# Performance work log

Hardware: AMD Instinct MI355X
Metric: run time of the kernel (lower is better)

## Reference

```python
import math
import jax, jax.numpy as jnp
from jax import lax

D_MODEL = 1024
BATCH = 4
SEQ = 8192
DEPTH = 2

GRID_W = 64
CTX_LEN = 256
N_BRANCH = 4
BRANCH_WIDTH = 256
POOL_WIDTH = 256
POOL_GROUPS = 4
POOL_GROUP_DIM = POOL_WIDTH // POOL_GROUPS
POOL_WINDOWS = (2, 4, 8, 16)
NA_HEADS = 4
NA_HEAD_DIM = 64
NA_WIDTH = NA_HEADS * NA_HEAD_DIM
NA_ROWS = 8
NA_COLS = 16
DIFF_HEADS = 4
DIFF_HEAD_DIM = 32
DIFF_QK_WIDTH = DIFF_HEADS * 2 * DIFF_HEAD_DIM
DIFF_V_WIDTH = DIFF_HEADS * 2 * DIFF_HEAD_DIM
MLA_HEADS = 4
MLA_NOPE_DIM = 64
MLA_ROPE_DIM = 32
MLA_V_DIM = 64
MLA_Q_RANK = 256
MLA_KV_RANK = 128
FFN_HIDDEN = 2816
N_ADA = 9
ROPE_BASE = 10000.0
Q_BLOCK = 128
NORM_EPS = 1e-6
NEG_INF = -1e30
MIX_SPLITS = (POOL_WIDTH, NA_WIDTH, NA_WIDTH, NA_WIDTH, DIFF_QK_WIDTH, DIFF_QK_WIDTH, DIFF_V_WIDTH, MLA_Q_RANK, MLA_KV_RANK, MLA_ROPE_DIM, N_BRANCH * D_MODEL)
MIX_IN_WIDTH = sum(MIX_SPLITS)


def rmsnorm(x, g):
    xf = x.astype(jnp.float32)
    y = xf * lax.rsqrt(jnp.mean(xf * xf, axis=-1, keepdims=True) + NORM_EPS)
    return (y * g.astype(jnp.float32)).astype(x.dtype)


def modulate(xn, shift, scale):
    return xn * (1 + scale) + shift


def swiglu(x, w_in, w_out):
    a, b = jnp.split(x @ w_in, 2, axis=-1)
    return (jax.nn.silu(a) * b) @ w_out


def split_heads(t, h):
    b, n, _ = t.shape
    return t.reshape(b, n, h, -1).transpose(0, 2, 1, 3)


def merge_heads(t):
    b, h, n, d = t.shape
    return t.transpose(0, 2, 1, 3).reshape(b, n, h * d)


def split_mix(proj):
    points, acc = [], 0
    for w in MIX_SPLITS[:-1]:
        acc += w
        points.append(acc)
    return jnp.split(proj, points, axis=-1)


def rope_tables(n, rot_dim):
    t = jnp.arange(n, dtype=jnp.int32)
    pos = jnp.stack([t // GRID_W, t % GRID_W], axis=0).astype(jnp.float32)
    half = rot_dim // 2
    inv = ROPE_BASE ** (-jnp.arange(0, half, 2, dtype=jnp.float32) / half)
    ang = pos[:, :, None] * inv
    return jnp.cos(ang), jnp.sin(ang)


def apply_axial_rope(x, cos, sin):
    half = x.shape[-1] // 2
    quarter = half // 2
    outs = []
    for a in range(2):
        xa = x[..., a * half:(a + 1) * half].astype(jnp.float32)
        x1, x2 = xa[..., :quarter], xa[..., quarter:]
        outs.append(x1 * cos[a] - x2 * sin[a])
        outs.append(x1 * sin[a] + x2 * cos[a])
    return jnp.concatenate(outs, axis=-1).astype(x.dtype)


def sweep_query_blocks(fn, q, axis):
    n = q.shape[axis]
    nb = n // Q_BLOCK
    qb = q.reshape(q.shape[:axis] + (nb, Q_BLOCK) + q.shape[axis + 1:])
    qb = jnp.moveaxis(qb, axis, 0)
    out = lax.map(fn, qb)
    out = jnp.moveaxis(out, 0, 2)
    return out.reshape(out.shape[:2] + (n, out.shape[-1]))


def softmax_attend(q, k, v, scale):
    s = jnp.einsum('bhqd,bhkd->bhqk', q, k).astype(jnp.float32) * scale
    p = jax.nn.softmax(s, axis=-1).astype(v.dtype)
    return jnp.einsum('bhqk,bhkd->bhqd', p, v)


def centred_mean_minus_self(u, w):
    n = u.shape[1]
    cs = jnp.cumsum(u.astype(jnp.float32), axis=1)
    cs = jnp.pad(cs, ((0, 0), (1, 0), (0, 0)))
    i = jnp.arange(n)
    lo = jnp.clip(i - w // 2, 0, n)
    hi = jnp.clip(i - w // 2 + w, 0, n)
    cnt = (hi - lo).astype(jnp.float32)
    mean = (cs[:, hi] - cs[:, lo]) / cnt[None, :, None]
    return mean.astype(u.dtype) - u


def pool_mixer(u, w_grp, scale):
    b, n, _ = u.shape
    ug = u.reshape(b, n, POOL_GROUPS, POOL_GROUP_DIM)
    pooled = jnp.stack([centred_mean_minus_self(ug[:, :, g], w) for g, w in enumerate(POOL_WINDOWS)], axis=2)
    y = jnp.einsum('bngc,gce->bnge', pooled, w_grp).reshape(b, n, POOL_WIDTH)
    return y * scale


def neighbourhood_attention(q, k, v, kc, vc, rpb):
    b, h, n, dh = q.shape
    rows = n // GRID_W
    kr = min(NA_ROWS, rows)
    scale = dh ** -0.5
    r = jnp.arange(rows)
    key_rows = jnp.clip(r - kr // 2, 0, rows - kr)[:, None] + jnp.arange(kr)[None, :]
    j = jnp.arange(GRID_W)
    col_start = jnp.clip(j - NA_COLS // 2, 0, GRID_W - NA_COLS)
    col_ok = (j[None, :] >= col_start[:, None]) & (j[None, :] < col_start[:, None] + NA_COLS)
    dr = key_rows - r[:, None]
    dc = jnp.clip(j[None, :] - j[:, None] + NA_COLS - 1, 0, 2 * NA_COLS - 2)
    bias = jnp.take(rpb[:, dr + NA_ROWS - 1], dc, axis=-1).astype(jnp.float32)
    bias = jnp.where(col_ok, bias, NEG_INF).transpose(0, 1, 3, 2, 4)
    qg = q.reshape(b, h, rows, GRID_W, dh)
    kg = k.reshape(b, h, rows, GRID_W, dh)[:, :, key_rows]
    vg = v.reshape(b, h, rows, GRID_W, dh)[:, :, key_rows]
    s_loc = jnp.einsum('bhrqd,bhrikd->bhrqik', qg, kg).astype(jnp.float32) * scale + bias[None]
    s_ctx = jnp.einsum('bhrqd,bhld->bhrql', qg, kc).astype(jnp.float32) * scale
    n_loc = kr * GRID_W
    s = jnp.concatenate([s_loc.reshape(b, h, rows, GRID_W, n_loc), s_ctx], axis=-1)
    p = jax.nn.softmax(s, axis=-1).astype(v.dtype)
    p_loc = p[..., :n_loc].reshape(b, h, rows, GRID_W, kr, GRID_W)
    out = jnp.einsum('bhrqik,bhrikd->bhrqd', p_loc, vg) + jnp.einsum('bhrql,bhld->bhrqd', p[..., n_loc:], vc)
    return out.reshape(b, h, n, dh)


def diff_heads(t):
    b, n, _ = t.shape
    return t.reshape(b, n, DIFF_HEADS, 2, DIFF_HEAD_DIM).transpose(0, 2, 3, 1, 4)


def diff_attend(q, k, v, lam):
    s = jnp.einsum('bhcqd,bhckd->bhcqk', q, k).astype(jnp.float32) * DIFF_HEAD_DIM ** -0.5
    p = jax.nn.softmax(s, axis=-1)
    w = (p[:, :, 0] - lam * p[:, :, 1]).astype(v.dtype)
    return jnp.einsum('bhqk,bhke->bhqe', w, v)


def mla_project(qa, kva, kr, lp, rope):
    q = split_heads(rmsnorm(qa, lp['mla_q_norm_g']) @ lp['mla_w_qb'], MLA_HEADS)
    kv = split_heads(rmsnorm(kva, lp['mla_kv_norm_g']) @ lp['mla_w_kvb'], MLA_HEADS)
    q_nope, q_rope = q[..., :MLA_NOPE_DIM], q[..., MLA_NOPE_DIM:]
    k_nope, v = kv[..., :MLA_NOPE_DIM], kv[..., MLA_NOPE_DIM:]
    kr = kr[:, None]
    if rope is not None:
        q_rope = apply_axial_rope(q_rope, *rope)
        kr = apply_axial_rope(kr, *rope)
    q = jnp.concatenate([q_nope, q_rope], axis=-1)
    k = jnp.concatenate([k_nope, jnp.broadcast_to(kr, k_nope.shape[:-1] + (MLA_ROPE_DIM,))], axis=-1)
    return q, k, v


def merge_branches(ys, gate, w_branch, w_out):
    b, n, _ = gate.shape
    g = jax.nn.sigmoid(gate).reshape(b, n, N_BRANCH, D_MODEL)
    merged = g[:, :, 0] * (ys[0] @ w_branch[0])
    for i in range(1, N_BRANCH):
        merged = merged + g[:, :, i] * (ys[i] @ w_branch[i])
    return merged @ w_out


def token_mixing(u, uc, lp, lam_init, rope_diff, rope_mla, ctx_out):
    (a_pool, a_nq, a_nk, a_nv, a_dq, a_dk, a_dv, a_mq, a_mkv, a_mkr, a_gate) = split_mix(u @ lp['mix_w_in'])
    (c_pool, c_nq, c_nk, c_nv, c_dq, c_dk, c_dv, c_mq, c_mkv, c_mkr, c_gate) = split_mix(uc @ lp['mix_w_in'])
    y_pool = pool_mixer(a_pool, lp['pool_w'], lp['pool_scale'])
    nk_c, nv_c = split_heads(c_nk, NA_HEADS), split_heads(c_nv, NA_HEADS)
    y_na = merge_heads(neighbourhood_attention(split_heads(a_nq, NA_HEADS), split_heads(a_nk, NA_HEADS), split_heads(a_nv, NA_HEADS), nk_c, nv_c, lp['na_rpb']))
    dl = lp['diff_lambda'].astype(jnp.float32)
    lam = jnp.exp(jnp.sum(dl[0] * dl[1])) - jnp.exp(jnp.sum(dl[2] * dl[3])) + lam_init
    dq = apply_axial_rope(diff_heads(a_dq), *rope_diff)
    dk = apply_axial_rope(diff_heads(a_dk), *rope_diff)
    dv = split_heads(a_dv, DIFF_HEADS)
    dq_c, dk_c, dv_c = diff_heads(c_dq), diff_heads(c_dk), split_heads(c_dv, DIFF_HEADS)
    dk_all = jnp.concatenate([dk, dk_c], axis=3)
    dv_all = jnp.concatenate([dv, dv_c], axis=2)
    d_out = sweep_query_blocks(lambda qb: diff_attend(qb, dk_all, dv_all, lam), dq, axis=3)
    def diff_post(o):
        return merge_heads(rmsnorm(o, lp['diff_subln_g']) * (1.0 - lam_init))
    y_diff = diff_post(d_out)
    mla_scale = (MLA_NOPE_DIM + MLA_ROPE_DIM) ** -0.5
    mq, mk, mv = mla_project(a_mq, a_mkv, a_mkr, lp, rope_mla)
    mq_c, mk_c, mv_c = mla_project(c_mq, c_mkv, c_mkr, lp, None)
    mk_all = jnp.concatenate([mk, mk_c], axis=2)
    mv_all = jnp.concatenate([mv, mv_c], axis=2)
    y_mla = merge_heads(sweep_query_blocks(lambda qb: softmax_attend(qb, mk_all, mv_all, mla_scale), mq, axis=2))
    y = merge_branches([y_pool, y_na, y_diff, y_mla], a_gate, lp['branch_w_out'], lp['mix_w_out'])
    if not ctx_out:
        return y, None
    yc_pool = pool_mixer(c_pool, lp['pool_w'], lp['pool_scale'])
    yc_na = merge_heads(softmax_attend(split_heads(c_nq, NA_HEADS), nk_c, nv_c, NA_HEAD_DIM ** -0.5))
    yc_diff = diff_post(diff_attend(dq_c, dk_c, dv_c, lam))
    yc_mla = merge_heads(softmax_attend(mq_c, mk_c, mv_c, mla_scale))
    yc = merge_branches([yc_pool, yc_na, yc_diff, yc_mla], c_gate, lp['branch_w_out'], lp['mix_w_out'])
    return y, yc


def trunk_layer(h, hc, ada_lat, ada_ctx, lp, lam_init, rope_diff, rope_mla, ctx_out):
    m = jnp.split(ada_lat[:, None, :], N_ADA, axis=-1)
    mc = jnp.split(ada_ctx[None, :], N_ADA, axis=-1)

    def ffn_update(t, mod, sub, ffn_idx):
        tn = modulate(rmsnorm(t, lp['norm_g'][sub]), mod[3 * sub], mod[3 * sub + 1])
        return t + 0.5 * mod[3 * sub + 2] * swiglu(tn, lp['ffn_w_in'][ffn_idx], lp['ffn_w_out'][ffn_idx])

    h = ffn_update(h, m, 0, 0)
    hc = ffn_update(hc, mc, 0, 0)
    u = modulate(rmsnorm(h, lp['norm_g'][1]), m[3], m[4])
    uc = modulate(rmsnorm(hc, lp['norm_g'][1]), mc[3], mc[4])
    y, yc = token_mixing(u, uc, lp, lam_init, rope_diff, rope_mla, ctx_out)
    h = h + m[5] * y
    h = ffn_update(h, m, 2, 1)
    if ctx_out:
        hc = hc + mc[5] * yc
        hc = ffn_update(hc, mc, 2, 1)
    return h, hc


def setup_inputs(seed: int = 0) -> dict:
    key = jax.random.key(seed)
# ... rest of the reference not shown
```

## Files before the change

kernel.hip:

```cpp
#include <hip/hip_runtime.h>
#include <hip/hip_cooperative_groups.h>
#include <cstdio>
namespace cg = cooperative_groups;

#define LAS __attribute__((address_space(3)))
typedef unsigned short bf16_t;
typedef short bf16x8 __attribute__((ext_vector_type(8)));
typedef short s16x4 __attribute__((ext_vector_type(4)));
typedef float f32x4 __attribute__((ext_vector_type(4)));
typedef float f32x16 __attribute__((ext_vector_type(16)));
typedef unsigned u32x4 __attribute__((ext_vector_type(4)));
typedef unsigned u32x2 __attribute__((ext_vector_type(2)));

#ifndef PROBE_Q
#define PROBE_Q (-1)
#endif
#ifndef N_LAUNCH_MODE
#define N_LAUNCH_MODE 1
#endif

constexpr int RL = 32768, RA = 33792, FH = 2816;
constexpr int PJW = 2304;
constexpr int C_NQ = 256, C_NK = 512, C_NV = 768, C_DQ = 1024, C_DK = 1280, C_DV = 1536, C_MQ = 1792, C_MKV = 2048, C_MKR = 2176;
constexpr float LOG2E = 1.4426950408889634f;
// ... 582 lines not shown
            float s0 = 0.f, s1 = 0.f, s2 = 0.f, s3 = 0.f;
#pragma unroll
            for (int i = 0; i < 16; ++i) {
                const int off = i - 8, tt = t + off; const bool ok = (off >= -hw) && (off < hw) && (tt >= 0) && (tt < n);
                const u32x2 v = *(const u32x2*)(PJ + (size_t)(sbase + (ok ? tt : t)) * PJW + 4 * lane); const float wg = ok ? 1.0f : 0.0f;
                s0 += wg * bf_lo(v.x); s1 += wg * bf_hi(v.x); s2 += wg * bf_lo(v.y); s3 += wg * bf_hi(v.y); }
            const float ic = 1.0f / (float)(hi - lo); const u32x2 sv = *(const u32x2*)(prow + 4 * lane);
            u32x2 w; w.x = cvt_pk_bf16(s0 * ic - bf_lo(sv.x), s1 * ic - bf_hi(sv.x)); w.y = cvt_pk_bf16(s2 * ic - bf_lo(sv.y), s3 * ic - bf_hi(sv.y));
            *(u32x2*)(YB + (size_t)row * 1024 + 4 * lane) = w;
        }
        {
            const u32x2 q = *(const u32x2*)(prow + C_MQ + 4 * lane); const unsigned kv = *(const unsigned*)(prow + C_MKV + 2 * lane);
            float sq = bf_lo(q.x) * bf_lo(q.x) + bf_hi(q.x) * bf_hi(q.x) + bf_lo(q.y) * bf_lo(q.y) + bf_hi(q.y) * bf_hi(q.y);
            float sk = bf_lo(kv) * bf_lo(kv) + bf_hi(kv) * bf_hi(kv);
            sq = wave_sum(sq); sk = wave_sum(sk);
            if (lane == 0) { RSTD[row * 2] = rsqrtf(sq * (1.0f / 256.0f) + NEPS); RSTD[row * 2 + 1] = rsqrtf(sk * (1.0f / 128.0f) + NEPS); }
        }
        if (lane < 34) {
            const bool iskr = lane >= 32; const int a = lane & 1;
            bf16_t* ep = iskr ? prow + C_MKR + a * 16 : prow + ((lane >> 4) ? C_DK : C_DQ) + ((lane >> 1) & 7) * 32 + a * 16;
            const u32x4 e0 = *(const u32x4*)ep, e1 = *(const u32x4*)(ep + 8);
            float x1[8], x2[8];
            x1[0] = bf_lo(e0.x); x1[1] = bf_hi(e0.x); x1[2] = bf_lo(e0.y); x1[3] = bf_hi(e0.y); x1[4] = bf_lo(e0.z); x1[5] = bf_hi(e0.z); x1[6] = bf_lo(e0.w); x1[7] = bf_hi(e0.w);
            x2[0] = bf_lo(e1.x); x2[1] = bf_hi(e1.x); x2[2] = bf_lo(e1.y); x2[3] = bf_hi(e1.y); x2[4] = bf_lo(e1.z); x2[5] = bf_hi(e1.z); x2[6] = bf_lo(e1.w); x2[7] = bf_hi(e1.w);
            if (lat) { const int pos = a ? (t & 63) : (t >> 6);
#pragma unroll
                for (int i = 0; i < 8; ++i) { const float2 cs = RT[pos * 8 + i]; const float o1 = x1[i] * cs.x - x2[i] * cs.y, o2 = x1[i] * cs.y + x2[i] * cs.x; x1[i] = o1; x2[i] = o2; } }
            u32x4 w0, w1; w0.x = cvt_pk_bf16(x1[0], x1[1]); w0.y = cvt_pk_bf16(x1[2], x1[3]); w0.z = cvt_pk_bf16(x1[4], x1[5]); w0.w = cvt_pk_bf16(x1[6], x1[7]);
            w1.x = cvt_pk_bf16(x2[0], x2[1]); w1.y = cvt_pk_bf16(x2[2], x2[3]); w1.z = cvt_pk_bf16(x2[4], x2[5]); w1.w = cvt_pk_bf16(x2[6], x2[7]);
            if (iskr) {
#pragma unroll
                for (int hh = 0; hh < 4; ++hh) { bf16_t* kp = MK + (size_t)row * 384 + hh * 96 + 64 + a * 16; *(u32x4*)kp = w0; *(u32x4*)(kp + 8) = w1; }
            } else if (lat) { *(u32x4*)ep = w0; *(u32x4*)(ep + 8) = w1; }
        }
    }
}

#define MFMA32(a, b, c) __builtin_amdgcn_mfma_f32_32x32x16_bf16((a), (b), (c), 0, 0, 0)
typedef float f32x2 __attribute__((ext_vector_type(2)));
template <int MODE>
__device__ __forceinline__ void attn_item(PK p, int l, LAS unsigned char* lds, int b, int h, int qb, bool ctxq, float lam, float lam_init) {
    constexpr int NCOMP = (MODE == 1) ? 2 : 1, NKS = (MODE == 0) ? 4 : ((MODE == 1) ? 2 : 6), KW = NCOMP * NKS * 16, KCH = KW / 8, KSTR = KW * 2 + 16, VSTR = 192;
    constexpr int KBUF = 64 * KSTR, VBUF = 64 * VSTR, BUFSZ = KBUF + VBUF, BIAS_OFF = 3 * BUFSZ;
    constexpr bool STAG = (MODE != 0);
    const int tid = opaque_tid(), w = tid >> 6, lane = tid & 63, g = lane >> 5, l32 = lane & 31;
    unsigned char* ws = p->ws;
    const bf16_t* PJ = (const bf16_t*)(ws + OFF_B);
    const bf16_t *Qp, *Kp, *Vp; int ldq, ldk, ldv, outoff; float scale;
    if (MODE == 0) { Qp = PJ + C_NQ + 64 * h; Kp = PJ + C_NK + 64 * h; Vp = PJ + C_NV + 64 * h; ldq = ldk = ldv = PJW; outoff = 256 + 64 * h; scale = 0.125f; }
    else if (MODE == 1) { Qp = PJ + C_DQ + 64 * h; Kp = PJ + C_DK + 64 * h; Vp = PJ + C_DV + 64 * h; ldq = ldk = ldv = PJW; outoff = 512 + 64 * h; scale = 0.17677669529663687f; }
    else { Qp = (const bf16_t*)(ws + OFF_D) + 96 * h; Kp = (const bf16_t*)(ws + OFF_MK) + 96 * h; Vp = (const bf16_t*)(ws + OFF_MV) + 64 * h; ldq = ldk = 384; ldv = 256; outoff = 768 + 64 * h; scale = 0.10206207261596575f; }
    const float cs = scale * LOG2E;
    int qrow0, loc0, nloc;
    if (ctxq) { qrow0 = RL + b * 256; loc0 = 0; nloc = 0; }
    else { qrow0 = b * 8192 + qb * 256;
        if (MODE == 0) { const int r0 = qb * 4; loc0 = clampi(r0 - 4, 0, 120); nloc = clampi(r0 - 1, 0, 120) + 8 - loc0; } else { loc0 = 0; nloc = 128; } }
    const int nt = nloc + 4;
    const bool nabias = (MODE == 0) && !ctxq;
    constexpr bool PIPE = (MODE == 2);
    const bool late = STAG && !PIPE && (w >= 4);
    const int rw = qb * 4 + (w >> 1), sw = clampi(rw - 4, 0, 120);
    const int jq = 32 * (w & 1) + l32, cst = clampi(jq - 8, 0, 48);
    if (nabias && tid < 465) ((LAS float*)(lds + BIAS_OFF))[tid] = p->na_rpb[(size_t)(l * 4 + h) * 465 + tid] * LOG2E;

    const size_t qrow = (size_t)qrow0 + 32 * w + l32;
    bf16x8 qf[NCOMP * NKS];
#pragma unroll
    for (int i = 0; i < NCOMP * NKS; ++i) {
        const u32x4 raw = *(const u32x4*)(Qp + qrow * ldq + 16 * i + 8 * g);
        u32x4 sc4; sc4.x = cvt_pk_bf16(bf_lo(raw.x) * cs, bf_hi(raw.x) * cs); sc4.y = cvt_pk_bf16(bf_lo(raw.y) * cs, bf_hi(raw.y) * cs);
        sc4.z = cvt_pk_bf16(bf_lo(raw.z) * cs, bf_hi(raw.z) * cs); sc4.w = cvt_pk_bf16(bf_lo(raw.w) * cs, bf_hi(raw.w) * cs);
        qf[i] = __builtin_bit_cast(bf16x8, sc4);
    }

    const int kr0 = tid / KCH, kc0 = tid % KCH, kr1 = (tid + 512) / KCH, kc1 = (tid + 512) % KCH, vr = tid >> 3, vc = tid & 7;
    const bool hask1 = (KCH == 12) && (tid < 256);
    u32x4 rk0, rk1 = (u32x4){0u, 0u, 0u, 0u}, rv;
#define TILE_ROW(t) ((t) < nloc ? (b * 8192 + 64 * (loc0 + (t))) : (RL + b * 256 + 64 * ((t) - nloc)))
#define LOAD_TILE(t) do { const size_t _tb = (size_t)TILE_ROW(t); rk0 = *(const u32x4*)(Kp + (_tb + kr0) * ldk + kc0 * 8); \
        if (hask1) rk1 = *(const u32x4*)(Kp + (_tb + kr1) * ldk + kc1 * 8); rv = *(const u32x4*)(Vp + (_tb + vr) * ldv + vc * 8); } while (0)
#define STORE_TILE(buf) do { LAS unsigned char* _kb = lds + (buf) * BUFSZ; *(LAS u32x4*)(_kb + kr0 * KSTR + kc0 * 16) = rk0; \
        if (hask1) *(LAS u32x4*)(_kb + kr1 * KSTR + kc1 * 16) = rk1; *(LAS u32x4*)(_kb + KBUF + vr * VSTR + vc * 16) = rv; } while (0)

    float mrun[NCOMP], lsum[NCOMP]; f32x16 O[NCOMP][2];
#pragma unroll
    for (int c = 0; c < NCOMP; ++c) { mrun[c] = -1e30f; lsum[c] = 0.f;
#pragma unroll
        for (int dt = 0; dt < 2; ++dt)
#pragma unroll
            for (int r = 0; r < 16; ++r) O[c][dt][r] = 0.f; }
    bf16x8 P[NCOMP][2][2];
#pragma unroll
    for (int c = 0; c < NCOMP; ++c)
#pragma unroll
        for (int kt = 0; kt < 2; ++kt)
#pragma unroll
            for (int s2 = 0; s2 < 2; ++s2) P[c][kt][s2] = (bf16x8){0, 0, 0, 0, 0, 0, 0, 0};

    LOAD_TILE(0); STORE_TILE(0); __syncthreads();
    const int koff = l32 * KSTR + g * 16;
    const int i16 = lane & 15, tq = i16 >> 2, tp = i16 & 3, blk = (lane >> 4) & 1;
    const int voff = (4 * g + tq) * VSTR + (16 * blk + 4 * tp) * 2;
#define PV_TILE(buf) do { LAS unsigned char* _vb = lds + (buf) * BUFSZ + KBUF + voff; \
        _Pragma("unroll") for (int kt = 0; kt < 2; ++kt) { bf16x8 vf[2][2]; \
            _Pragma("unroll") for (int s2 = 0; s2 < 2; ++s2) _Pragma("unroll") for (int dt = 0; dt < 2; ++dt) { LAS unsigned char* vp = _vb + (32 * kt + 16 * s2) * VSTR + dt * 64; \
                const s16x4 lo = __builtin_amdgcn_ds_read_tr16_b64_v4i16((LAS s16x4*)vp); const s16x4 hi = __builtin_amdgcn_ds_read_tr16_b64_v4i16((LAS s16x4*)(vp + 8 * VSTR)); \
                vf[s2][dt] = __builtin_shufflevector(lo, hi, 0, 1, 2, 3, 4, 5, 6, 7); } \
            __builtin_amdgcn_s_setprio(1); \
            _Pragma("unroll") for (int s2 = 0; s2 < 2; ++s2) _Pragma("unroll") for (int dt = 0; dt < 2; ++dt) _Pragma("unroll") for (int c = 0; c < NCOMP; ++c) O[c][dt] = MFMA32(vf[s2][dt], P[c][kt][s2], O[c][dt]); \
            __builtin_amdgcn_s_setprio(0); } } while (0)

#define PV_TILE_C(buf, cc) do { LAS unsigned char* _vb = lds + (buf) * BUFSZ + KBUF + voff; \
        _Pragma("unroll") for (int kt = 0; kt < 2; ++kt) { bf16x8 vf[2][2]; \
            _Pragma("unroll") for (int s2 = 0; s2 < 2; ++s2) _Pragma("unroll") for (int dt = 0; dt < 2; ++dt) { LAS unsigned char* vp = _vb + (32 * kt + 16 * s2) * VSTR + dt * 64; \
                const s16x4 lo = __builtin_amdgcn_ds_read_tr16_b64_v4i16((LAS s16x4*)vp); const s16x4 hi = __builtin_amdgcn_ds_read_tr16_b64_v4i16((LAS s16x4*)(vp + 8 * VSTR)); \
                vf[s2][dt] = __builtin_shufflevector(lo, hi, 0, 1, 2, 3, 4, 5, 6, 7); } \
            __builtin_amdgcn_s_setprio(1); \
            _Pragma("unroll") for (int s2 = 0; s2 < 2; ++s2) _Pragma("unroll") for (int dt = 0; dt < 2; ++dt) O[cc][dt] = MFMA32(vf[s2][dt], P[cc][kt][s2], O[cc][dt]); \
            __builtin_amdgcn_s_setprio(0); } } while (0)
    bf16x8 Pold[NCOMP][2][2];
#pragma unroll
    for (int c = 0; c < NCOMP; ++c)
#pragma unroll
        for (int kt = 0; kt < 2; ++kt)
#pragma unroll
            for (int s2 = 0; s2 < 2; ++s2) Pold[c][kt][s2] = (bf16x8){0, 0, 0, 0, 0, 0, 0, 0};
#define PV_TILE_OLD(buf) do { LAS unsigned char* _vb = lds + (buf) * BUFSZ + KBUF + voff; \
        _Pragma("unroll") for (int kt = 0; kt < 2; ++kt) { bf16x8 vf[2][2]; \
            _Pragma("unroll") for (int s2 = 0; s2 < 2; ++s2) _Pragma("unroll") for (int dt = 0; dt < 2; ++dt) { LAS unsigned char* vp = _vb + (32 * kt + 16 * s2) * VSTR + dt * 64; \
                const s16x4 lo = __builtin_amdgcn_ds_read_tr16_b64_v4i16((LAS s16x4*)vp); const s16x4 hi = __builtin_amdgcn_ds_read_tr16_b64_v4i16((LAS s16x4*)(vp + 8 * VSTR)); \
                vf[s2][dt] = __builtin_shufflevector(lo, hi, 0, 1, 2, 3, 4, 5, 6, 7); } \
            _Pragma("unroll") for (int s2 = 0; s2 < 2; ++s2) _Pragma("unroll") for (int dt = 0; dt < 2; ++dt) _Pragma("unroll") for (int c = 0; c < NCOMP; ++c) O[c][dt] = MFMA32(vf[s2][dt], Pold[c][kt][s2], O[c][dt]); } } while (0)
    bool pend = false, zref = false; int pbuf = 0, cbuf = 0;
    for (int t = 0; t < nt; ++t) {
        const bool more = (t + 1 < nt);
        if (more) LOAD_TILE(t + 1);
        bool active = true; int krow = 0;
        if (nabias && t < nloc) { krow = loc0 + t; active = (krow >= sw) && (krow < sw + 8); }
        bool slow = (MODE == 0) || (t == 0);
        if (active) {
          again:
            LAS unsigned char* Kb = lds + cbuf * BUFSZ + koff;
            f32x16 S[NCOMP][2];
#pragma unroll
            for (int c = 0; c < NCOMP; ++c)
#pragma unroll
                for (int kt = 0; kt < 2; ++kt) {
                    bf16x8 kf[NKS];
#pragma unroll
                    for (int ks = 0; ks < NKS; ++ks) kf[ks] = *(const LAS bf16x8*)(Kb + kt * 32 * KSTR + (c * NKS + ks) * 32);
#pragma unroll
                    for (int r = 0; r < 16; ++r) S[c][kt][r] = 0.f;
                    __builtin_amdgcn_s_setprio(1);
#pragma unroll
                    for (int ks = 0; ks < NKS; ++ks) S[c][kt] = MFMA32(kf[ks], qf[c * NKS + ks], S[c][kt]);
                    __builtin_amdgcn_s_setprio(0);
                }
            if (STAG && late && pend) { PV_TILE(pbuf); pend = false; }
            float mxc[NCOMP], mnw[NCOMP];
            if (!slow) {
#pragma unroll
                for (int c = 0; c < NCOMP; ++c) mnw[c] = mrun[c];
            } else {
#pragma unroll
            for (int c = 0; c < NCOMP; ++c) {
                float mx = -1e30f;
                if (nabias && t < nloc) {
                    const LAS float* bt = (const LAS float*)(lds + BIAS_OFF) + (krow - rw + 7) * 31;
#pragma unroll
                    for (int kt = 0; kt < 2; ++kt)
#pragma unroll
                        for (int r = 0; r < 16; ++r) { const int jk = 32 * kt + (r & 3) + 8 * (r >> 2) + 4 * g; const bool ok = (jk >= cst) && (jk < cst + 16);
                            const float bv = bt[clampi(jk - jq + 15, 0, 30)]; const float xv = ok ? (S[c][kt][r] + bv) : -1e30f; S[c][kt][r] = xv; mx = fmaxf(mx, xv); }
                } else {
#pragma unroll
                    for (int kt = 0; kt < 2; ++kt)
#pragma unroll
                        for (int r = 0; r < 16; r += 2) mx = fmaxf(fmaxf(mx, S[c][kt][r]), S[c][kt][r + 1]);
                }
                mxc[c] = mx;
            }
#pragma unroll
            for (int c = 0; c < NCOMP; ++c) mxc[c] = fmaxf(mxc[c], shflx(mxc[c], 32));
            bool grow = false;
#pragma unroll
            for (int c = 0; c < NCOMP; ++c) { mnw[c] = fmaxf(mrun[c], mxc[c]); grow = grow || (mnw[c] > mrun[c]); }
            if (MODE != 0) {
                bool big = false;
#pragma unroll
                for (int c = 0; c < NCOMP; ++c) big = big || !(fabsf(mnw[c]) < 40.0f);
                zref = (t == 0) && !__any(big);
                if (zref) {
#pragma unroll
                    for (int c = 0; c < NCOMP; ++c) mnw[c] = 0.0f; }
            }
            if (__any(grow)) {
#pragma unroll
                for (int c = 0; c < NCOMP; ++c) { const float alpha = fast_exp2(mrun[c] - mnw[c]); lsum[c] *= alpha;
#pragma unroll
                    for (int dt = 0; dt < 2; ++dt) O[c][dt] *= alpha;
                    mrun[c] = mnw[c]; }
            }
            }
            if (!zref) {
#pragma unroll
            for (int c = 0; c < NCOMP; ++c) { const f32x2 m2 = (f32x2){mnw[c], mnw[c]};
#pragma unroll
                for (int kt = 0; kt < 2; ++kt)
#pragma unroll
                    for (int r = 0; r < 16; r += 2) { const f32x2 d = (f32x2){S[c][kt][r], S[c][kt][r + 1]} - m2; S[c][kt][r] = d.x; S[c][kt][r + 1] = d.y; } }
            }
            if (PIPE) PV_TILE_OLD(pbuf);
#pragma unroll
            for (int c = 0; c < NCOMP; ++c)
#pragma unroll
                for (int kt = 0; kt < 2; ++kt)
#pragma unroll
                    for (int r = 0; r < 16; ++r) S[c][kt][r] = fast_exp2(S[c][kt][r]);
#pragma unroll
            for (int c = 0; c < NCOMP; ++c) { f32x2 rs2 = (f32x2){0.f, 0.f};
#pragma unroll
                for (int kt = 0; kt < 2; ++kt)
#pragma unroll
                    for (int s2 = 0; s2 < 2; ++s2) { u32x4 pk;
#pragma unroll
                        for (int e = 0; e < 4; ++e) { const f32x2 ev = (f32x2){S[c][kt][8 * s2 + 2 * e], S[c][kt][8 * s2 + 2 * e + 1]}; rs2 += ev; pk[e] = cvt_pk_bf16(ev.x, ev.y); }
                        P[c][kt][s2] = __builtin_bit_cast(bf16x8, pk); }
                mxc[c] = rs2.x + rs2.y; }
            if (PIPE) {
                __builtin_amdgcn_sched_group_barrier(0x100, 16, 0);
#pragma unroll
                for (int i = 0; i < 8; ++i) { __builtin_amdgcn_sched_group_barrier(0x008, 1, 0); __builtin_amdgcn_sched_group_barrier(0x400, 4, 0); __builtin_amdgcn_sched_group_barrier(0x002, 4, 0); }
            }
            if (!slow) { bool bad = false;
#pragma unroll
                for (int c = 0; c < NCOMP; ++c) bad = bad || !(mxc[c] < 1.0e18f);
                if (__any(bad)) { slow = true;
                    if (PIPE) {
#pragma unroll
                        for (int c = 0; c < NCOMP; ++c)
#pragma unroll
                            for (int kt = 0; kt < 2; ++kt)
#pragma unroll
                                for (int s2 = 0; s2 < 2; ++s2) Pold[c][kt][s2] = (bf16x8){0, 0, 0, 0, 0, 0, 0, 0}; }
                    goto again; } }
#pragma unroll
            for (int c = 0; c < NCOMP; ++c) lsum[c] += mxc[c];
            if (PIPE) {
#pragma unroll
                for (int c = 0; c < NCOMP; ++c)
#pragma unroll
                    for (int kt = 0; kt < 2; ++kt)
#pragma unroll
                        for (int s2 = 0; s2 < 2; ++s2) Pold[c][kt][s2] = P[c][kt][s2];
                pbuf = cbuf;
            } else {
            if (!(STAG && late)) PV_TILE(cbuf);
            if (STAG && late) { pend = true; pbuf = cbuf; }
            }
        }
        const int nbuf = (cbuf == 2) ? 0 : cbuf + 1;
        if (more) STORE_TILE(nbuf);
        __syncthreads();
        cbuf = nbuf;
    }
    if (STAG && late && pend) PV_TILE(pbuf);
    if (PIPE) PV_TILE_OLD(pbuf);
#undef PV_TILE_OLD
#undef PV_TILE
#undef PV_TILE_C
#undef TILE_ROW
#undef LOAD_TILE
#undef STORE_TILE
    float inv[NCOMP];
#pragma unroll
    for (int c = 0; c < NCOMP; ++c) { const float lt = lsum[c] + shflx(lsum[c], 32); inv[c] = 1.0f / lt; }
    bf16_t* op = (bf16_t*)(ws + OFF_A) + qrow * 1024 + outoff;
    if (MODE == 1) {
        const float li1 = lam * inv[NCOMP - 1]; float ss = 0.f;
#pragma unroll
        for (int dt = 0; dt < 2; ++dt)
#pragma unroll
            for (int r = 0; r < 16; ++r) { const float o = O[0][dt][r] * inv[0] - li1 * O[NCOMP - 1][dt][r]; O[0][dt][r] = o; ss += o * o; }
        ss += shflx(ss, 32);
        const float rstd = rsqrtf(ss * (1.0f / 64.0f) + NEPS) * (1.0f - lam_init);
        const float* sg = p->diff_subln_g + l * 64;
#pragma unroll
        for (int dt = 0; dt < 2; ++dt)
#pragma unroll
            for (int rq = 0; rq < 4; ++rq) { const int dv = 32 * dt + 8 * rq + 4 * g; const f32x4 gg = *(const f32x4*)(sg + dv);
                u32x2 wv; wv.x = cvt_pk_bf16(O[0][dt][4 * rq] * rstd * gg[0], O[0][dt][4 * rq + 1] * rstd * gg[1]); wv.y = cvt_pk_bf16(O[0][dt][4 * rq + 2] * rstd * gg[2], O[0][dt][4 * rq + 3] * rstd * gg[3]);
                *(u32x2*)(op + dv) = wv; }
    } else {
#pragma unroll
        for (int dt = 0; dt < 2; ++dt)
#pragma unroll
            for (int rq = 0; rq < 4; ++rq) { const int dv = 32 * dt + 8 * rq + 4 * g;
                u32x2 wv; wv.x = cvt_pk_bf16(O[0][dt][4 * rq] * inv[0], O[0][dt][4 * rq + 1] * inv[0]); wv.y = cvt_pk_bf16(O[0][dt][4 * rq + 2] * inv[0], O[0][dt][4 * rq + 3] * inv[0]);
                *(u32x2*)(op + dv) = wv; }
    }
    __syncthreads();
}

__device__ void attn_phase(PK p, int l, LAS unsigned char* lds) {
    const float lam_init = (l == 0) ? 0.2f : 0.35550906759502f;
    const float* dl = p->diff_lambda + l * 128;
    float d01 = 0.f, d23 = 0.f;
    for (int i = 0; i < 32; ++i) { d01 += dl[i] * dl[32 + i]; d23 += dl[64 + i] * dl[96 + i]; }
    const float lam = expf(d01) - expf(d23) + lam_init;
    const int nItems = 1536 + (l == 0 ? 48 : 0);
    for (int it = opaque_bid(); it < nItems; it += opaque_gdim()) {
        if (it < 1536) {
            const int ty = it >> 9, idx = it & 511, bh = ((idx & 7) << 1) | (idx >> 8), b = bh >> 2, h = bh & 3, qb = (idx >> 3) & 31;
            if (ty == 0) attn_item<1>(p, l, lds, b, h, qb, false, lam, lam_init);
            else if (ty == 1) attn_item<2>(p, l, lds, b, h, qb, false, lam, lam_init);
            else attn_item<0>(p, l, lds, b, h, qb, false, lam, lam_init);
        } else {
            const int idx = it - 1536, ty = idx >> 4, b = (idx >> 2) & 3, h = idx & 3;
            if (ty == 0) attn_item<1>(p, l, lds, b, h, 0, true, lam, lam_init);
            else if (ty == 1) attn_item<2>(p, l, lds, b, h, 0, true, lam, lam_init);
            else attn_item<0>(p, l, lds, b, h, 0, true, lam, lam_init);
        }
    }
}

constexpr int PH_PER_LAYER = 14, N_PHASES = 2 * PH_PER_LAYER + 1;

__device__ __forceinline__ void run_phase(PK p, int ph, LAS unsigned char* lds, float rcoef) {
    unsigned char* ws = p->ws;
    pg8::StaticOrder S;
    if (ph == N_PHASES - 1) { final_norm_phase(p->out, p->final_norm_g); return; }
    int l = ph / PH_PER_LAYER; const int q = ph % PH_PER_LAYER;
#define OPQL asm volatile("" : "+s"(l))
#define HC ((float*)(ws + OFF_HC))
#define MOD ((const float*)(ws + OFF_MOD) + (size_t)l * 5 * 9216)
#define TN ((bf16_t*)(ws + OFF_A))
#define HID ((bf16_t*)(ws + OFF_B))
#define Mlate ((l == 0) ? RA : RL)
    switch (q) {
    case 0: OPQL; layer_prep_phase(p, l, lds); break;
    case 1: OPQL; if (l == 0) norm_mod_phase(p->x, p->ctx, p->out, HC, p->norm_g + (l * 3 + 0) * 1024, MOD, TN, RA, nullptr, 0);
            else norm_mod_phase(p->out, HC, nullptr, nullptr, p->norm_g + (l * 3 + 0) * 1024, MOD, TN, RA, (const float*)(ws + OFF_PB), 11); break;
    case 2: case 12: { OPQL; const int f = (q == 2) ? 0 : 1; const int M = (q == 2) ? RA : Mlate;
        pg8::Gemm g{TN, (const bf16_t*)(ws + OFF_W1) + (size_t)f * 5632 * 1024, M, 5632, 1024, 1024, 1024}; S.init(M, 5632, opaque_gdim(), opaque_bid());
        EpiSwiglu E{HID}; pg8::gemm_phase(lds, g, S, E); } break;
    case 4: OPQL; norm_mod_phase(p->out, HC, nullptr, nullptr, p->norm_g + (l * 3 + 1) * 1024, MOD + 3 * 1024, TN, RA, (const float*)(ws + OFF_PB), 11); break;
    case 5: { OPQL; pg8::Gemm g{TN, (const bf16_t*)(ws + OFF_WM), RA, 6400, 1024, 1024, 1024}; S.init(RA, 6400, opaque_gdim(), opaque_bid());
        EpiPJ E{(bf16_t*)(ws + OFF_B), ws + OFF_C}; pg8::gemm_phase(lds, g, S, E); } break;
    case 6: prep_phase(p); break;
    case 7: { OPQL; pg8::Gemm g{(const bf16_t*)(ws + OFF_B) + C_MQ, (const bf16_t*)(ws + OFF_WL), RA, 1024, 384, PJW, 384}; S.init(RA, 1024, opaque_gdim(), opaque_bid());
        EpiMLA E{(bf16_t*)(ws + OFF_D), (bf16_t*)(ws + OFF_MK), (bf16_t*)(ws + OFF_MV), (const float*)(ws + OFF_RSTD), (const float2*)(ws + OFF_ROPE)}; pg8::gemm_phase(lds, g, S, E); } break;
    case 8: OPQL; attn_phase(p, l, lds); break;
    case 9: { OPQL; pg8::Gemm g{(const bf16_t*)(ws + OFF_A), (const bf16_t*)(ws + OFF_WB), Mlate, 1024, 1024, 1024, 1024}; S.init(Mlate, 1024, opaque_gdim(), opaque_bid());
        EpiMerge E{ws + OFF_C, (bf16_t*)(ws + OFF_D)}; pg8::gemm_phase(lds, g, S, E); } break;
    case 3: case 13: case 10: { OPQL;
        const bool isout = (q == 10); const int f = (q == 13) ? 1 : 0;
        const bf16_t* A = isout ? (const bf16_t*)(ws + OFF_D) : (const bf16_t*)HID;
        const bf16_t* Bt = isout ? (const bf16_t*)(ws + OFF_WO) : (const bf16_t*)(ws + OFF_W2) + (size_t)f * 1024 * FH;
        const int K = isout ? 1024 : FH;
        const float* gate = MOD + (isout ? 5 : (q == 3 ? 2 : 8)) * 1024;
        const float coef = (isout ? 1.0f : 0.5f) * rcoef;
        const bool withctx = (q == 3) || (l == 0);
        { pg8::Gemm g{A, Bt, RL, 1024, K, K, K}; S.init(RL, 1024, opaque_gdim(), opaque_bid());
          EpiResid E{p->out, HC, gate, coef}; pg8::gemm_phase(lds, g, S, E); }
        if (withctx) {
            const int nsu = 16 * (K / 256);
            for (int su = opaque_bid(); su < nsu; su += opaque_gdim()) {
                const int ks = su >> 4, pmn = su & 15;
                pg8::SingleUnit SU; SU.pm = 128 + (pmn >> 2); SU.pn = pmn & 3; SU.has = true;
                pg8::Gemm g2{A + ks * 256, Bt + ks * 256, RA, 1024, 256, K, K};
                EpiPartial E2{(float*)(ws + OFF_PB) + (size_t)ks * 1024 * 1024, gate + 4 * 9216, coef}; pg8::gemm_phase(lds, g2, SU, E2);
            }
        }
    } break;
    case 11: OPQL; norm_mod_phase(p->out, HC, nullptr, nullptr, p->norm_g + (l * 3 + 2) * 1024, MOD + 6 * 1024, TN, Mlate, (const float*)(ws + OFF_PB), 4); break;
    }
#undef OPQL
#undef HC
#undef MOD
#undef TN
#undef HID
#undef Mlate
}

__global__ void __launch_bounds__(512, 2) fwd_megakernel(Params p) {
    extern __shared__ __attribute__((aligned(16))) unsigned char shm[];
    LAS unsigned char* lds = (LAS unsigned char*)shm;
#if N_LAUNCH_MODE == 1
    cg::grid_group grid = cg::this_grid();
    const int ph_lo = p.ph_lo, ph_hi = p.ph_hi;
    volatile LAS unsigned* st = (volatile LAS unsigned*)(lds + pg8::STAGE_BYTES);
    unsigned* bar = (unsigned*)(p.ws + OFF_BAR);
    if (opaque_tid() < 4) st[opaque_tid()] = 0u;
    if (opaque_bid() == 0) for (int i = opaque_tid(); i < XCD_BAR_WORDS; i += 512) bar[i] = 0u;
    __syncthreads();
#if PROBE_Q >= 0
    const int nseq = 2 * (PH_PER_LAYER + 1) + 1;
    for (int i = 0; i < nseq; ++i) {
        int ph;
        if (i == nseq - 1) ph = N_PHASES - 1;
        else { const int li = i / (PH_PER_LAYER + 1), r = i % (PH_PER_LAYER + 1); ph = li * PH_PER_LAYER + (r <= PROBE_Q ? r : r - 1); }
        PK pk = (PK)__builtin_amdgcn_kernarg_segment_ptr();
        asm volatile("" : "+s"(pk));
        run_phase(pk, ph, lds, 1.0f);
        if (i == 0) { grid.sync(); xcd_barrier_post(bar); }
        else if (i + 1 < nseq) xcd_barrier(bar, st);
    }
#else
    for (int ph = ph_lo; ph < ph_hi; ++ph) {
        PK pk = (PK)__builtin_amdgcn_kernarg_segment_ptr();
        asm volatile("" : "+s"(pk));
        run_phase(pk, ph, lds, 1.0f);
        if (ph == ph_lo) { grid.sync(); xcd_barrier_post(bar); }
        else if (ph + 1 < ph_hi) xcd_barrier(bar, st);
    }
#endif
#else
    const int ph_lo = p.ph_lo, ph_hi = p.ph_hi;
    for (int ph = ph_lo; ph < ph_hi; ++ph) { PK pk = (PK)__builtin_amdgcn_kernarg_segment_ptr(); asm volatile("" : "+s"(pk)); run_phase(pk, ph, lds, 1.0f); }
#endif
}

extern "C" void kernel_launch(void* const* d_in, const int* in_sizes, int n_in, void* d_out, int out_size, void* d_ws, size_t ws_size, hipStream_t stream) {
    constexpr int LDS_BYTES = pg8::STAGE_BYTES + 16;
    static int grid_blocks = 0;
    if (grid_blocks == 0) {
        if (n_in != 22 || ws_size < WS_END) { fprintf(stderr, "kernel_launch: unexpected inputs (n_in %d, ws %zu < %zu)\n", n_in, ws_size, (size_t)WS_END); grid_blocks = -1; return; }
        int dev = 0, cus = 0, per_cu = 0;
        hipGetDevice(&dev); hipDeviceGetAttribute(&cus, hipDeviceAttributeMultiprocessorCount, dev);
        if (hipFuncSetAttribute((const void*)fwd_megakernel, hipFuncAttributeMaxDynamicSharedMemorySize, LDS_BYTES) != hipSuccess) { fprintf(stderr, "hipFuncSetAttribute failed\n"); grid_blocks = -1; return; }
        if (hipOccupancyMaxActiveBlocksPerMultiprocessor(&per_cu, (const void*)fwd_megakernel, 512, LDS_BYTES) != hipSuccess || per_cu < 1) per_cu = 1;
        (void)hipGetLastError();
        grid_blocks = cus * 1;
    }
    if (grid_blocks < 0) return;
    Params hp{};
    const float** pp = (const float**)&hp;
    for (int i = 0; i < 22; ++i) pp[i] = (const float*)d_in[i];
    hp.out = (float*)d_out; hp.ws = (unsigned char*)d_ws;
#if N_LAUNCH_MODE == 1
    hp.ph_lo = 0; hp.ph_hi = N_PHASES;
    void* args[] = {&hp};
    hipError_t e = hipLaunchCooperativeKernel((const void*)fwd_megakernel, dim3(grid_blocks), dim3(512), args, LDS_BYTES, stream);
    if (e != hipSuccess) fprintf(stderr, "cooperative launch failed: %s (grid %d)\n", hipGetErrorString(e), grid_blocks);
#else
    for (int ph = 0; ph < N_PHASES; ++ph) { hp.ph_lo = ph; hp.ph_hi = ph + 1; hipLaunchKernelGGL(fwd_megakernel, dim3(grid_blocks), dim3(512), LDS_BYTES, stream, hp); }
#endif
}
```

Measured before the change: 6.791 ms.

## Add dedicated software-pipelined MLA attention item with lazy max rescaling

Replaces the generic MLA attention path with a specialised routine. It keeps a four-buffer LDS ring for K/V tiles, overlaps the QK MFMA of the next tile with the PV MFMA of the previous tile, and interleaves instructions using sched_group_barrier. It also uses a lazy online-softmax scheme that fixes the reference max from the first tile and only rescales when the exp sums overflow a threshold. This cuts per-tile max reductions and exposed latency, at the cost of more registers and LDS, and it relies on the score magnitudes staying bounded.

```diff
diff --git a/kernel.hip b/kernel.hip
--- a/kernel.hip
+++ b/kernel.hip
@@ -908,6 +908,110 @@
     __syncthreads();
 }
 
+__device__ __forceinline__ void attn_item_mla2(PK p, int l, LAS unsigned char* lds, int b, int h, int qb, bool ctxq) {
+    constexpr int NKS = 6, KCH = 12, KSTR = 208, VSTR = 192, KBUF = 64 * KSTR, VBUF = 64 * VSTR, BUFSZ = KBUF + VBUF;
+    const int tid = opaque_tid(), w = tid >> 6, lane = tid & 63, g = lane >> 5, l32 = lane & 31;
+    unsigned char* ws = p->ws;
+    const bf16_t* Qp = (const bf16_t*)(ws + OFF_D) + 96 * h; const bf16_t* Kp = (const bf16_t*)(ws + OFF_MK) + 96 * h; const bf16_t* Vp = (const bf16_t*)(ws + OFF_MV) + 64 * h;
+    constexpr int ldq = 384, ldk = 384, ldv = 256; const int outoff = 768 + 64 * h;
+    const float cs = 0.10206207261596575f * LOG2E;
+    const int qrow0 = ctxq ? RL + b * 256 : b * 8192 + qb * 256, nloc = ctxq ? 0 : 128, nt = nloc + 4;
+    const size_t qrow = (size_t)qrow0 + 32 * w + l32;
+    bf16x8 qf[NKS];
+#pragma unroll
+    for (int i = 0; i < NKS; ++i) {
+        const u32x4 raw = *(const u32x4*)(Qp + qrow * ldq + 16 * i + 8 * g);
+        u32x4 sc4; sc4.x = cvt_pk_bf16(bf_lo(raw.x) * cs, bf_hi(raw.x) * cs); sc4.y = cvt_pk_bf16(bf_lo(raw.y) * cs, bf_hi(raw.y) * cs);
+        sc4.z = cvt_pk_bf16(bf_lo(raw.z) * cs, bf_hi(raw.z) * cs); sc4.w = cvt_pk_bf16(bf_lo(raw.w) * cs, bf_hi(raw.w) * cs);
+        qf[i] = __builtin_bit_cast(bf16x8, sc4);
+    }
+    const int kr0 = tid / KCH, kc0 = tid % KCH, kr1 = (tid + 512) / KCH, kc1 = (tid + 512) % KCH, vr = tid >> 3, vc = tid & 7;
+    const bool hask1 = tid < 256;
+    u32x4 rk0, rk1 = (u32x4){0u, 0u, 0u, 0u}, rv;
+#define M2_ROW(t) ((t) < nloc ? (b * 8192 + 64 * (t)) : (RL + b * 256 + 64 * ((t) - nloc)))
+#define M2_LOAD(t) do { const size_t _tb = (size_t)M2_ROW(t); rk0 = *(const u32x4*)(Kp + (_tb + kr0) * ldk + kc0 * 8); \
+        if (hask1) rk1 = *(const u32x4*)(Kp + (_tb + kr1) * ldk + kc1 * 8); rv = *(const u32x4*)(Vp + (_tb + vr) * ldv + vc * 8); } while (0)
+#define M2_STORE(buf) do { LAS unsigned char* _kb = lds + (buf) * BUFSZ; *(LAS u32x4*)(_kb + kr0 * KSTR + kc0 * 16) = rk0; \
+        if (hask1) *(LAS u32x4*)(_kb + kr1 * KSTR + kc1 * 16) = rk1; *(LAS u32x4*)(_kb + KBUF + vr * VSTR + vc * 16) = rv; } while (0)
+    const int koff = l32 * KSTR + g * 16;
+    const int i16 = lane & 15, tq = i16 >> 2, tp = i16 & 3, blk = (lane >> 4) & 1;
+    const int voff = (4 * g + tq) * VSTR + (16 * blk + 4 * tp) * 2;
+#define M2_QK(SX, buf) do { LAS unsigned char* _kb = lds + (buf) * BUFSZ + koff; \
+        _Pragma("unroll") for (int kt = 0; kt < 2; ++kt) { bf16x8 kf[NKS]; \
+            _Pragma("unroll") for (int ks = 0; ks < NKS; ++ks) kf[ks] = *(const LAS bf16x8*)(_kb + kt * 32 * KSTR + ks * 32); \
+            _Pragma("unroll") for (int r = 0; r < 16; ++r) SX[kt][r] = 0.f; \
+            _Pragma("unroll") for (int ks = 0; ks < NKS; ++ks) SX[kt] = MFMA32(kf[ks], qf[ks], SX[kt]); } } while (0)
+#define M2_PVOLD(buf) do { LAS unsigned char* _vb = lds + (buf) * BUFSZ + KBUF + voff; \
+        _Pragma("unroll") for (int kt = 0; kt < 2; ++kt) { bf16x8 vf[2][2]; \
+            _Pragma("unroll") for (int s2 = 0; s2 < 2; ++s2) _Pragma("unroll") for (int dt = 0; dt < 2; ++dt) { LAS unsigned char* vp = _vb + (32 * kt + 16 * s2) * VSTR + dt * 64; \
+                const s16x4 lo = __builtin_amdgcn_ds_read_tr16_b64_v4i16((LAS s16x4*)vp); const s16x4 hi = __builtin_amdgcn_ds_read_tr16_b64_v4i16((LAS s16x4*)(vp + 8 * VSTR)); \
+                vf[s2][dt] = __builtin_shufflevector(lo, hi, 0, 1, 2, 3, 4, 5, 6, 7); } \
+            _Pragma("unroll") for (int s2 = 0; s2 < 2; ++s2) _Pragma("unroll") for (int dt = 0; dt < 2; ++dt) O[dt] = MFMA32(vf[s2][dt], Pold[kt][s2], O[dt]); } } while (0)
+#define M2_EXP(SX, PX, RS) do { _Pragma("unroll") for (int kt = 0; kt < 2; ++kt) _Pragma("unroll") for (int r = 0; r < 16; ++r) SX[kt][r] = fast_exp2(SX[kt][r]); \
+        f32x2 _rs2 = (f32x2){0.f, 0.f}; \
+        _Pragma("unroll") for (int kt = 0; kt < 2; ++kt) _Pragma("unroll") for (int s2 = 0; s2 < 2; ++s2) { u32x4 pk; \
+            _Pragma("unroll") for (int e = 0; e < 4; ++e) { const f32x2 ev = (f32x2){SX[kt][8 * s2 + 2 * e], SX[kt][8 * s2 + 2 * e + 1]}; _rs2 += ev; pk[e] = cvt_pk_bf16(ev.x, ev.y); } \
+            PX[kt][s2] = __builtin_bit_cast(bf16x8, pk); } \
+        RS = _rs2.x + _rs2.y; } while (0)
+#define M2_SUB(SX, mref) do { const f32x2 _m2 = (f32x2){mref, mref}; \
+        _Pragma("unroll") for (int kt = 0; kt < 2; ++kt) _Pragma("unroll") for (int r = 0; r < 16; r += 2) { const f32x2 d = (f32x2){SX[kt][r], SX[kt][r + 1]} - _m2; SX[kt][r] = d.x; SX[kt][r + 1] = d.y; } } while (0)
+#define M2_MAX(SX, MX) do { float _mx = -1e30f; _Pragma("unroll") for (int kt = 0; kt < 2; ++kt) _Pragma("unroll") for (int r = 0; r < 16; r += 2) _mx = fmaxf(fmaxf(_mx, SX[kt][r]), SX[kt][r + 1]); \
+        MX = fmaxf(_mx, shflx(_mx, 32)); } while (0)
+    float lsum = 0.f, mrun; f32x16 O[2];
+#pragma unroll
+    for (int dt = 0; dt < 2; ++dt)
+#pragma unroll
+        for (int r = 0; r < 16; ++r) O[dt][r] = 0.f;
+    bf16x8 Pold[2][2];
+#pragma unroll
+    for (int kt = 0; kt < 2; ++kt)
+#pragma unroll
+        for (int s2 = 0; s2 < 2; ++s2) Pold[kt][s2] = (bf16x8){0, 0, 0, 0, 0, 0, 0, 0};
+    f32x16 SA[2], SB[2];
+    M2_LOAD(0); M2_STORE(0); M2_LOAD(1); M2_STORE(1); __syncthreads();
+    M2_QK(SA, 0);
+    bool zref;
+    { float mx0; M2_MAX(SA, mx0); zref = !__any(!(fabsf(mx0) < 40.0f)); mrun = zref ? 0.0f : mx0; }
+    int pbuf = 0;
+#define M2_BODY(SC, SN, tt) do { const int _cb = (tt) & 3; \
+        if ((tt) + 2 < nt) M2_LOAD((tt) + 2); \
+        if (!zref) M2_SUB(SC, mrun); \
+        bf16x8 Pn[2][2]; float rs; \
+        M2_QK(SN, ((tt) + 1) & 3); \
+        M2_PVOLD(pbuf); \
+        M2_EXP(SC, Pn, rs); \
+        _Pragma("unroll") for (int i = 0; i < 20; ++i) { __builtin_amdgcn_sched_group_barrier(0x100, 2, 0); __builtin_amdgcn_sched_group_barrier(0x008, 1, 0); \
+            __builtin_amdgcn_sched_group_barrier(0x400, 2, 0); __builtin_amdgcn_sched_group_barrier(0x002, 2, 0); } \
+        if (__any(!(rs < 1.0e18f))) {        \
+            M2_QK(SC, _cb); float mxr; M2_MAX(SC, mxr); const float mnew = fmaxf(mrun, mxr); const float alpha = fast_exp2(mrun - mnew); \
+            lsum *= alpha; O[0] *= alpha; O[1] *= alpha; mrun = mnew; zref = false; M2_SUB(SC, mrun); M2_EXP(SC, Pn, rs); } \
+        lsum += rs; \
+        _Pragma("unroll") for (int kt = 0; kt < 2; ++kt) _Pragma("unroll") for (int s2 = 0; s2 < 2; ++s2) Pold[kt][s2] = Pn[kt][s2]; \
+        pbuf = _cb; \
+        if ((tt) + 2 < nt) M2_STORE(((tt) + 2) & 3); \
+        __syncthreads(); } while (0)
+    for (int t = 0; t < nt; t += 2) { M2_BODY(SA, SB, t); M2_BODY(SB, SA, t + 1); }
+    M2_PVOLD(pbuf);
+    const float lt = lsum + shflx(lsum, 32); const float inv = 1.0f / lt;
+    bf16_t* op = (bf16_t*)(ws + OFF_A) + qrow * 1024 + outoff;
+#pragma unroll
+    for (int dt = 0; dt < 2; ++dt)
+#pragma unroll
+        for (int rq = 0; rq < 4; ++rq) { const int dv = 32 * dt + 8 * rq + 4 * g;
+            u32x2 wv; wv.x = cvt_pk_bf16(O[dt][4 * rq] * inv, O[dt][4 * rq + 1] * inv); wv.y = cvt_pk_bf16(O[dt][4 * rq + 2] * inv, O[dt][4 * rq + 3] * inv);
+            *(u32x2*)(op + dv) = wv; }
+    __syncthreads();
+#undef M2_ROW
+#undef M2_LOAD
+#undef M2_STORE
+#undef M2_QK
+#undef M2_PVOLD
+#undef M2_EXP
+#undef M2_SUB
+#undef M2_MAX
+#undef M2_BODY
+}
+
 __device__ void attn_phase(PK p, int l, LAS unsigned char* lds) {
     const float lam_init = (l == 0) ? 0.2f : 0.35550906759502f;
     const float* dl = p->diff_lambda + l * 128;
@@ -919,12 +1023,12 @@
         if (it < 1536) {
             const int ty = it >> 9, idx = it & 511, bh = ((idx & 7) << 1) | (idx >> 8), b = bh >> 2, h = bh & 3, qb = (idx >> 3) & 31;
             if (ty == 0) attn_item<1>(p, l, lds, b, h, qb, false, lam, lam_init);
-            else if (ty == 1) attn_item<2>(p, l, lds, b, h, qb, false, lam, lam_init);
+            else if (ty == 1) attn_item_mla2(p, l, lds, b, h, qb, false);
             else attn_item<0>(p, l, lds, b, h, qb, false, lam, lam_init);
         } else {
             const int idx = it - 1536, ty = idx >> 4, b = (idx >> 2) & 3, h = idx & 3;
             if (ty == 0) attn_item<1>(p, l, lds, b, h, 0, true, lam, lam_init);
-            else if (ty == 1) attn_item<2>(p, l, lds, b, h, 0, true, lam, lam_init);
+            else if (ty == 1) attn_item_mla2(p, l, lds, b, h, 0, true);
             else attn_item<0>(p, l, lds, b, h, 0, true, lam, lam_init);
         }
     }
```

Result: no change. 6.778 ms (-0.2%).
